# Optimization experiments

Hardware: AMD Instinct MI355X
Metric: run time of the kernel (lower is better)

Reference implementation:

```python
import math
import jax, jax.numpy as jnp
from jax import lax

D_MODEL = 1024
BATCH = 2
SEQ = 8192
DEPTH = 2

CHUNK = 64
Q_BLOCK = 128
ROPE_THETA = 500000.0
EPS = 1e-6

GLA_HEADS = 4
GLA_KEY_DIM = D_MODEL // 2
GLA_VAL_DIM = D_MODEL
GLA_DK = GLA_KEY_DIM // GLA_HEADS
GLA_DV = GLA_VAL_DIM // GLA_HEADS
GLA_LOW_RANK = 16
GLA_GATE_NORMALIZER = 16.0

SSM_D_INNER = 2 * D_MODEL
SSM_HEAD_DIM = 64
SSM_HEADS = SSM_D_INNER // SSM_HEAD_DIM
SSM_GROUPS = 4
SSM_HEADS_PER_GROUP = SSM_HEADS // SSM_GROUPS
SSM_STATE = 128
SSM_CONV_W = 4
SSM_BC_WIDTH = SSM_GROUPS * SSM_STATE
SSM_CONV_DIM = SSM_D_INNER + 2 * SSM_BC_WIDTH

DIFF_HEADS = 8
DIFF_HEAD_DIM = 64
DIFF_V_DIM = 2 * DIFF_HEAD_DIM
DIFF_QK_WIDTH = DIFF_HEADS * 2 * DIFF_HEAD_DIM
DIFF_V_WIDTH = DIFF_HEADS * DIFF_V_DIM
ROT_DIM = DIFF_HEAD_DIM // 4
DIFF_SUBLN_EPS = 1e-5

N_BRANCHES = 3
D_FF = 4 * D_MODEL

IN_SPLITS = (GLA_KEY_DIM, GLA_KEY_DIM, GLA_VAL_DIM, GLA_LOW_RANK, GLA_VAL_DIM,
             SSM_D_INNER, SSM_CONV_DIM, SSM_HEADS,
             DIFF_QK_WIDTH, DIFF_QK_WIDTH, DIFF_V_WIDTH,
             N_BRANCHES * D_MODEL)
IN_COLS = (GLA_KEY_DIM + GLA_KEY_DIM + GLA_VAL_DIM + GLA_LOW_RANK + GLA_VAL_DIM
           + SSM_D_INNER + SSM_CONV_DIM + SSM_HEADS
           + DIFF_QK_WIDTH + DIFF_QK_WIDTH + DIFF_V_WIDTH + N_BRANCHES * D_MODEL)


F32 = jnp.float32


def _rms(x, eps=EPS):
    xf = x.astype(F32)
    return xf * lax.rsqrt(jnp.mean(xf * xf, axis=-1, keepdims=True) + eps)


def rmsnorm(x, g):
    return (_rms(x) * g.astype(F32)).astype(x.dtype)


def _split_points():
    pts = []
    acc = 0
    for s in IN_SPLITS[:-1]:
        acc += s
        pts.append(acc)
    return pts


def segsum(t):
    T = t.shape[-1]
    tr = jnp.broadcast_to(t[..., :, None], t.shape + (T,))
    strict = jnp.tril(jnp.ones((T, T), bool), -1)
    cs = jnp.cumsum(jnp.where(strict, tr, 0.0), axis=-2)
    return jnp.where(jnp.tril(jnp.ones((T, T), bool)), cs, -jnp.inf)


def gla_mixer(q, k, v, gk_low, g_out, w_gk2, b_gk, norm_g):
    bsz, s_len, _ = q.shape
    nc = s_len // CHUNK
    gk = jax.nn.log_sigmoid(gk_low.astype(F32) @ w_gk2.astype(F32) + b_gk.astype(F32)) / GLA_GATE_NORMALIZER

    def to_chunks(t, d):
        return t.astype(F32).reshape(bsz, nc, CHUNK, GLA_HEADS, d).transpose(1, 0, 3, 2, 4)

    qc = to_chunks(q, GLA_DK) * (GLA_DK ** -0.5)
    kc = to_chunks(k, GLA_DK)
    vc = to_chunks(v, GLA_DV)
    bc = jnp.cumsum(to_chunks(gk, GLA_DK), axis=-2)
    causal = jnp.tril(jnp.ones((CHUNK, CHUNK), bool))

    def step(state, inp):
        qi, ki, vi, bi = inp
        o_inter = jnp.einsum('bhcd,bhde->bhce', qi * jnp.exp(bi), state)
        rel = bi[:, :, :, None, :] - bi[:, :, None, :, :]
        decay = jnp.exp(jnp.where(causal[:, :, None], rel, -jnp.inf))
        scores = jnp.einsum('bhid,bhjd,bhijd->bhij', qi, ki, decay)
        o = o_inter + jnp.einsum('bhij,bhje->bhie', scores, vi)
        b_last = bi[:, :, -1:, :]
        state = state * jnp.exp(b_last)[:, :, 0, :, None] + jnp.einsum(
            'bhcd,bhce->bhde', ki * jnp.exp(b_last - bi), vi)
        return state, o

    s0 = jnp.zeros((bsz, GLA_HEADS, GLA_DK, GLA_DV), F32)
    _, o = lax.scan(step, s0, (qc, kc, vc, bc))
    o = o.transpose(1, 0, 3, 2, 4).reshape(bsz, s_len, GLA_HEADS, GLA_DV)
    g = g_out.astype(F32).reshape(bsz, s_len, GLA_HEADS, GLA_DV)
    o = _rms(o) * norm_g.astype(F32) * jax.nn.silu(g)
    return o.reshape(bsz, s_len, GLA_VAL_DIM).astype(q.dtype)


def ssd_mixer(z, xbc, dt_raw, conv_w, conv_b, dt_bias, a_log, d_skip, norm_g):
    bsz, s_len, _ = z.shape
    nc = s_len // CHUNK
    G, R, P, N = SSM_GROUPS, SSM_HEADS_PER_GROUP, SSM_HEAD_DIM, SSM_STATE
    xp = jnp.pad(xbc.astype(F32), ((0, 0), (SSM_CONV_W - 1, 0), (0, 0)))
    conv = conv_b.astype(F32)
    for i in range(SSM_CONV_W):
        conv = conv + xp[:, i:i + s_len, :] * conv_w[i].astype(F32)
    xbc = jax.nn.silu(conv)
    xs = xbc[..., :SSM_D_INNER]
    bm = xbc[..., SSM_D_INNER:SSM_D_INNER + SSM_BC_WIDTH]
    cm = xbc[..., SSM_D_INNER + SSM_BC_WIDTH:]
    dt = jax.nn.softplus(dt_raw.astype(F32) + dt_bias.astype(F32))
    a = -jnp.exp(a_log.astype(F32))

    x_c = xs.reshape(bsz, nc, CHUNK, G, R, P)
    dtc = dt.reshape(bsz, nc, CHUNK, G, R)
    xdt = x_c * dtc[..., None]
    bc = bm.reshape(bsz, nc, CHUNK, G, N)
    cc = cm.reshape(bsz, nc, CHUNK, G, N)
    da = (dtc * a.reshape(G, R)).transpose(0, 3, 4, 1, 2)
    a_cum = jnp.cumsum(da, axis=-1)

    lmat = jnp.exp(segsum(da))
    y_diag = jnp.einsum('bclgn,bcsgn,bgrcls,bcsgrp->bclgrp', cc, bc, lmat, xdt)
    decay_states = jnp.exp(a_cum[..., -1:] - a_cum)
    states = jnp.einsum('bclgn,bgrcl,bclgrp->bcgrpn', bc, decay_states, xdt)
    states = jnp.concatenate([jnp.zeros_like(states[:, :1]), states], axis=1)
    chunk_decay = jnp.exp(segsum(jnp.pad(a_cum[..., -1], ((0, 0), (0, 0), (0, 0), (1, 0)))))
    states = jnp.einsum('bgrzc,bcgrpn->bzgrpn', chunk_decay, states)[:, :-1]
    y_off = jnp.einsum('bclgn,bcgrpn,bgrcl->bclgrp', cc, states, jnp.exp(a_cum))
    y = y_diag + y_off + x_c * d_skip.astype(F32).reshape(G, R)[:, :, None]
    y = y.reshape(bsz, s_len, SSM_D_INNER) * jax.nn.silu(z.astype(F32))
    y = _rms(y.reshape(bsz, s_len, G, SSM_D_INNER // G)).reshape(bsz, s_len, SSM_D_INNER)
    return (y * norm_g.astype(F32)).astype(z.dtype)


def partial_rope(t, cos, sin):
    half = ROT_DIM // 2
    t1 = t[..., :half]
    t2 = t[..., half:ROT_DIM]
    return jnp.concatenate([t1 * cos - t2 * sin, t2 * cos + t1 * sin, t[..., ROT_DIM:]], axis=-1)


def diff_mixer(q, k, v, positions, lq1, lk1, lq2, lk2, norm_g, lambda_init):
    bsz, s_len, _ = q.shape
    nb = s_len // Q_BLOCK
    q = q.astype(F32).reshape(bsz, s_len, DIFF_HEADS, 2, DIFF_HEAD_DIM)
    k = k.astype(F32).reshape(bsz, s_len, DIFF_HEADS, 2, DIFF_HEAD_DIM)
    v = v.astype(F32).reshape(bsz, s_len, DIFF_HEADS, DIFF_V_DIM)
    inv_freq = ROPE_THETA ** (-jnp.arange(0, ROT_DIM, 2, dtype=F32) / ROT_DIM)
    ang = positions.astype(F32)[..., None] * inv_freq
    cos = jnp.cos(ang)[:, :, None, None, :]
    sin = jnp.sin(ang)[:, :, None, None, :]
    q = partial_rope(q, cos, sin)
    k = partial_rope(k, cos, sin)
    lam = (jnp.exp(jnp.sum(lq1.astype(F32) * lk1.astype(F32)))
           - jnp.exp(jnp.sum(lq2.astype(F32) * lk2.astype(F32))) + lambda_init)

    qb = q.reshape(bsz, nb, Q_BLOCK, DIFF_HEADS, 2, DIFF_HEAD_DIM).transpose(1, 0, 3, 4, 2, 5)
    kt = k.transpose(0, 2, 3, 1, 4)
    vt = v.transpose(0, 2, 1, 3)
    key_chunk = jnp.arange(s_len) // CHUNK
    scale = DIFF_HEAD_DIM ** -0.5

    def attend(args):
        q_blk, blk = args
        q_chunk = (blk * Q_BLOCK + jnp.arange(Q_BLOCK)) // CHUNK
        allowed = key_chunk[None, :] <= q_chunk[:, None]
        s = jnp.einsum('bhtqd,bhtkd->bhtqk', q_blk, kt) * scale
        p = jax.nn.softmax(jnp.where(allowed, s, -jnp.inf), axis=-1)
        w = p[:, :, 0] - lam * p[:, :, 1]
        return jnp.einsum('bhqk,bhkd->bhqd', w, vt)

    o = lax.map(attend, (qb, jnp.arange(nb)))
    o = o.transpose(1, 0, 3, 2, 4).reshape(bsz, s_len, DIFF_HEADS, DIFF_V_DIM)
    o = _rms(o, DIFF_SUBLN_EPS) * norm_g.astype(F32) * (1.0 - lambda_init)
    return o.reshape(bsz, s_len, DIFF_V_WIDTH).astype(positions.dtype if False else jnp.result_type(norm_g))


def setup_inputs(seed: int = 0) -> dict:
    key = jax.random.key(seed)
    ks = jax.random.split(key, 32)

    def nrm(k, shape, scale):
        return jax.random.normal(k, shape, F32) * scale

    x = jax.random.normal(ks[0], (BATCH, SEQ, D_MODEL), F32)
    offset = jax.random.randint(ks[1], (BATCH,), 0, 4096, dtype=jnp.int32)
    positions = offset[:, None] + jnp.arange(SEQ, dtype=jnp.int32)[None, :]
    dt = jnp.exp(jax.random.uniform(ks[10], (DEPTH, SSM_HEADS), F32, math.log(1e-3), math.log(1e-1)))
    return {
        'x': x,
        'positions': positions,
        'norm_mix_g': 1.0 + nrm(ks[2], (DEPTH, D_MODEL), 0.01),
        'w_in': nrm(ks[3], (DEPTH, D_MODEL, IN_COLS), D_MODEL ** -0.5),
        'b_gate': nrm(ks[4], (DEPTH, N_BRANCHES * D_MODEL), 0.01),
        'gla_w_gk2': nrm(ks[5], (DEPTH, GLA_LOW_RANK, GLA_KEY_DIM), GLA_LOW_RANK ** -0.5),
        'gla_b_gk': nrm(ks[6], (DEPTH, GLA_KEY_DIM), 0.01),
        'gla_norm_g': 1.0 + nrm(ks[7], (DEPTH, GLA_DV), 0.01),
        'ssm_conv_w': nrm(ks[8], (DEPTH, SSM_CONV_W, SSM_CONV_DIM), SSM_CONV_W ** -0.5),
        'ssm_conv_b': nrm(ks[9], (DEPTH, SSM_CONV_DIM), 0.01),
        'ssm_dt_bias': dt + jnp.log(-jnp.expm1(-dt)),
        'ssm_a_log': jnp.log(jax.random.uniform(ks[11], (DEPTH, SSM_HEADS), F32, 1.0, 16.0)),
        'ssm_d': 1.0 + nrm(ks[12], (DEPTH, SSM_HEADS), 0.01),
        'ssm_norm_g': 1.0 + nrm(ks[13], (DEPTH, SSM_D_INNER), 0.01),
        'diff_lq1': nrm(ks[14], (DEPTH, DIFF_HEAD_DIM), 0.1),
        'diff_lk1': nrm(ks[15], (DEPTH, DIFF_HEAD_DIM), 0.1),
        'diff_lq2': nrm(ks[16], (DEPTH, DIFF_HEAD_DIM), 0.1),
        'diff_lk2': nrm(ks[17], (DEPTH, DIFF_HEAD_DIM), 0.1),
        'diff_norm_g': 1.0 + nrm(ks[18], (DEPTH, DIFF_V_DIM), 0.01),
        'w_br_gla': nrm(ks[19], (DEPTH, GLA_VAL_DIM, D_MODEL), GLA_VAL_DIM ** -0.5),
        'w_br_ssm': nrm(ks[20], (DEPTH, SSM_D_INNER, D_MODEL), SSM_D_INNER ** -0.5),
        'w_br_diff': nrm(ks[21], (DEPTH, DIFF_V_WIDTH, D_MODEL), DIFF_V_WIDTH ** -0.5),
        'w_out': nrm(ks[22], (DEPTH, D_MODEL, D_MODEL), D_MODEL ** -0.5),
        'norm_mlp_g': 1.0 + nrm(ks[23], (DEPTH, D_MODEL), 0.01),
        'w_mlp_up': nrm(ks[24], (DEPTH, D_MODEL, D_FF), D_MODEL ** -0.5),
        'w_mlp_down': nrm(ks[25], (DEPTH, D_FF, D_MODEL), D_FF ** -0.5),
        'norm_final_g': 1.0 + nrm(ks[26], (D_MODEL,), 0.01),
    }


# ... rest of the reference not shown
```

## Files before the change

### kernel.hip

```cpp
#include <hip/hip_runtime.h>
#include <hip/hip_cooperative_groups.h>
#include <cstdio>
#include <cstdint>
namespace cg = cooperative_groups;

#define LAS __attribute__((address_space(3)))
#define DI __device__ __forceinline__
typedef unsigned short bf16_t;
typedef short bf16x8 __attribute__((ext_vector_type(8)));
typedef short s16x4 __attribute__((ext_vector_type(4)));
typedef float f32x4 __attribute__((ext_vector_type(4)));
typedef float f32x16 __attribute__((ext_vector_type(16)));
typedef unsigned u32x4 __attribute__((ext_vector_type(4)));
typedef unsigned u32x2 __attribute__((ext_vector_type(2)));
typedef float f32x2_t __attribute__((ext_vector_type(2)));
typedef __bf16 bf16x2_t __attribute__((ext_vector_type(2)));

DI unsigned pk2(float lo, float hi) { f32x2_t v = {lo, hi}; bf16x2_t b = __builtin_convertvector(v, bf16x2_t); return __builtin_bit_cast(unsigned, b); }
DI bf16_t f2bf(float f) { return (bf16_t)(pk2(f, 0.f) & 0xffffu); }
DI float bf2f(unsigned b) { return __uint_as_float(b << 16); }
DI float bflo(unsigned w) { return __uint_as_float(w << 16); }
DI float bfhi(unsigned w) { return __uint_as_float(w & 0xffff0000u); }
DI f32x4 mfma16(bf16x8 a, bf16x8 b, f32x4 c) { return __builtin_amdgcn_mfma_f32_16x16x32_bf16(a, b, c, 0, 0, 0); }
DI f32x16 mfma32(bf16x8 a, bf16x8 b, f32x16 c) { return __builtin_amdgcn_mfma_f32_32x32x16_bf16(a, b, c, 0, 0, 0); }
// ... 483 lines not shown
}
DI void gla_scan(const Params& p) {
    const int gid = blockIdx.x * 512 + opaque_tid();
    for (int it = gid; it < 65536; it += gridDim.x * 512) {
        const int chain = it >> 13, e = it & 8191, b = chain >> 2, h = chain & 3;
        const int tile = (e >> 6) & 15, lane = e & 63, d0 = 16 * (tile >> 1) + (lane >> 4) * 4;
        f32x4* st = (f32x4*)(p.ws + WS_STG); const float* dec = (const float*)(p.ws + WS_DECG);
        f32x4 run = (f32x4){0.f, 0.f, 0.f, 0.f};
        for (int hb = 0; hb < 4; ++hb) {
            f32x4 u[8];
#pragma unroll
            for (int s = 0; s < 8; ++s) u[s] = st[(size_t)((b * 32 + hb * 8 + s) * 4 + h) * 8192 + e];
            asm volatile("" ::: "memory");
#pragma unroll
            for (int s = 0; s < 8; ++s) { const int un = (b * 32 + hb * 8 + s) * 4 + h; const f32x4 dc = *(const f32x4*)(dec + un * 128 + d0);
                st[(size_t)un * 8192 + e] = run; run = run * dc + u[s]; }
        }
    }
}

constexpr int S_ACUM = 0, S_DTV = 256, S_MISC = 512, S_XDT = 1024, S_XD2 = 10240, S_BN = 19456, S_BT = 36864, S_CN = 55296, S_GL = 72704, S_SB = 81920;
DI float softplusf_(float x) { const float e = __expf(x); return x > 20.f ? x : (x < -10.f ? e : __logf(1.f + e)); }
template <int MODE> DI void ssd_unit(const Params& p, int l, int un, LAS unsigned char* lds) {
    const int tid = opaque_tid(), lane = tid & 63, w = __builtin_amdgcn_readfirstlane(tid >> 6), r16 = lane & 15, quad = lane >> 4;
    const int sc = un >> 5, head = un & 31, g = head >> 3, tok0 = sc * 256;
    unsigned char* ws = p.ws;
    bf16_t* Zb = (bf16_t*)(ws + WS_R + (size_t)(head >> 4) * BLK) + (head & 15) * 64;
    const bf16_t* Xb = (const bf16_t*)(ws + WS_R + (size_t)(2 + (head >> 4)) * BLK) + (head & 15) * 64;
    const bf16_t* BCb = (const bf16_t*)(ws + WS_R + 4 * BLK);
    const float* small = (const float*)(ws + WS_SMALL);
    float* ssq = (float*)(ws + WS_SSQ);
    float* states = (float*)(ws + WS_STS) + (size_t)un * 8192;
    const float* cw = p.in[8] + (size_t)l * 4 * 3072; const float* cbias = p.in[9] + l * 3072;
    const float dtb = p.in[10][l * 32 + head], aneg = -__expf(p.in[11][l * 32 + head]), Dh = p.in[12][l * 32 + head];
    f32x4 st[4];
    if (MODE == 3) {
#pragma unroll
        for (int pb = 0; pb < 4; ++pb) { st[pb] = *(const f32x4*)(states + ((size_t)(w * 4 + pb) * 64 + lane) * 4);
            *(LAS u32x2*)(lds + S_SB + (16 * pb + r16) * 272 + (16 * w + quad * 4) * 2) = (u32x2){pk2(st[pb][0], st[pb][1]), pk2(st[pb][2], st[pb][3])}; }
    } else {
#pragma unroll
        for (int pb = 0; pb < 4; ++pb) st[pb] = (f32x4){0.f, 0.f, 0.f, 0.f};
    }
    const int px = tid & 63, tq = tid >> 6;
    float wx[4];
#pragma unroll
    for (int i = 0; i < 4; ++i) wx[i] = cw[i * 3072 + head * 64 + px];
    const float bx = cbias[head * 64 + px];
    float atot = 0.f;
    for (int j = 0; j < 4; ++j) {
        const int t0 = tok0 + 64 * j, s0 = t0 & (SEQ - 1);
        if (w == 0) {
            const float dt = softplusf_(small[(size_t)(t0 + lane) * 64 + 16 + head] + dtb);
            float cs = dt * aneg;
#pragma unroll
            for (int o = 1; o < 64; o <<= 1) { const float v = __shfl_up(cs, o); if (lane >= o) cs += v; }
            ((LAS float*)(lds + S_ACUM))[lane] = cs; ((LAS float*)(lds + S_DTV))[lane] = dt;
            if (lane == 63) ((LAS float*)(lds + S_MISC))[0] = cs;
        }
        __syncthreads();
        const float alast = ((const LAS float*)(lds + S_MISC))[0];
        atot += alast;
        {
            float xv[11];
#pragma unroll
            for (int k = 0; k < 11; ++k) { const int tt = tq * 8 - 3 + k; xv[k] = (s0 + tt >= 0) ? bf2f(Xb[(size_t)(t0 + tt) * 1024 + px]) : 0.f; }
            unsigned a1[4], a2[4]; float e1[2], e2[2];
#pragma unroll
            for (int i = 0; i < 8; ++i) { const int t = tq * 8 + i;
                const float cv = bx + xv[i] * wx[0] + xv[i + 1] * wx[1] + xv[i + 2] * wx[2] + xv[i + 3] * wx[3];
                const float xd = siluf_(cv) * ((const LAS float*)(lds + S_DTV))[t];
                e1[i & 1] = xd; e2[i & 1] = xd * __expf(alast - ((const LAS float*)(lds + S_ACUM))[t]);
                if (i & 1) { a1[i >> 1] = pk2(e1[0], e1[1]); a2[i >> 1] = pk2(e2[0], e2[1]); } }
            *(LAS u32x4*)(lds + S_XDT + px * 144 + tq * 16) = (u32x4){a1[0], a1[1], a1[2], a1[3]};
            *(LAS u32x4*)(lds + S_XD2 + px * 144 + tq * 16) = (u32x4){a2[0], a2[1], a2[2], a2[3]};
        }
        {
            const bf16_t* BCc = (const bf16_t*)(ws + WS_STG);
#pragma unroll
            for (int i = 0; i < 2; ++i) { const int pid = tid + 512 * i, c8 = pid >> 6, t = pid & 63;
                const u32x4 v = *(const u32x4*)(BCc + (size_t)(t0 + t) * 1024 + g * 128 + c8 * 8);
                if (MODE == 3) *(LAS u32x4*)(lds + S_BN + t * 272 + c8 * 16) = v;
                LAS bf16_t* bt = (LAS bf16_t*)(lds + S_BT) + (c8 * 8) * 72 + t;
#pragma unroll
                for (int e = 0; e < 4; ++e) { bt[(2 * e) * 72] = (bf16_t)(v[e] & 0xffffu); bt[(2 * e + 1) * 72] = (bf16_t)(v[e] >> 16); }
                if (MODE == 3) { const u32x4 cv = *(const u32x4*)(BCc + (size_t)(t0 + t) * 1024 + 512 + g * 128 + c8 * 8); *(LAS u32x4*)(lds + S_CN + t * 272 + c8 * 16) = cv; } }
        }
        __syncthreads();
        if (MODE == 3) {
            f32x4 y[2];
#pragma unroll
            for (int e = 0; e < 2; ++e) { const int x = 2 * w + e, tb = x >> 2, sb = x & 3;
                f32x4 a = (f32x4){0.f, 0.f, 0.f, 0.f};
                if (sb <= tb) a = mm16<4>(a, lds + S_BN + sb * 16 * 272, 272, lds + S_CN + tb * 16 * 272, 272, lane);
                const int t = 16 * tb + r16, sb0 = 16 * sb + quad * 4;
                const float act = ((const LAS float*)(lds + S_ACUM))[t], dtt = ((const LAS float*)(lds + S_DTV))[t];
                float v[4];
#pragma unroll
                for (int jj = 0; jj < 4; ++jj) { const int s = sb0 + jj; float val = 0.f;
                    if (s <= t) val = a[jj] * __expf(act - ((const LAS float*)(lds + S_ACUM))[s]);
                    if (s == t) val += Dh * __builtin_amdgcn_rcpf(dtt);
                    v[jj] = val; }
                *(LAS u32x2*)(lds + S_GL + t * 144 + sb0 * 2) = (u32x2){pk2(v[0], v[1]), pk2(v[2], v[3])};
                const int pb = sb;
                y[e] = mm16<4>((f32x4){0.f, 0.f, 0.f, 0.f}, lds + S_SB + pb * 16 * 272, 272, lds + S_CN + tb * 16 * 272, 272, lane);
                y[e] = y[e] * __expf(act);
            }
            __syncthreads();
            u32x2 zin[2];
#pragma unroll
            for (int e = 0; e < 2; ++e) { const int x = 2 * w + e; zin[e] = *(const u32x2*)(Zb + (size_t)(t0 + 16 * (x >> 2) + r16) * 1024 + 16 * (x & 3) + quad * 4); }
            asm volatile("" ::: "memory");
#pragma unroll
            for (int e = 0; e < 2; ++e) { const int x = 2 * w + e, tb = x >> 2, pb = x & 3;
                y[e] = mm16<2>(y[e], lds + S_XDT + pb * 16 * 144, 144, lds + S_GL + tb * 16 * 144, 144, lane);
                const int t = 16 * tb + r16; bf16_t* zp = Zb + (size_t)(t0 + t) * 1024 + 16 * pb + quad * 4;
                const u32x2 zw = zin[e];
                f32x4 r; r[0] = y[e][0] * siluf_(bflo(zw.x)); r[1] = y[e][1] * siluf_(bfhi(zw.x)); r[2] = y[e][2] * siluf_(bflo(zw.y)); r[3] = y[e][3] * siluf_(bfhi(zw.y));
                float ss = r[0] * r[0] + r[1] * r[1] + r[2] * r[2] + r[3] * r[3];
                ss += __shfl_xor(ss, 16); ss += __shfl_xor(ss, 32);
                if (quad == 0) atomicAdd(ssq + (size_t)(t0 + t) * 4 + g, ss);
                *(u32x2*)zp = (u32x2){pk2(r[0], r[1]), pk2(r[2], r[3])}; }
        }
        {
            const float da = __expf(alast);
#pragma unroll
            for (int pb = 0; pb < 4; ++pb) { st[pb] = st[pb] * da;
                st[pb] = mm16<2>(st[pb], lds + S_BT + w * 16 * 144, 144, lds + S_XD2 + pb * 16 * 144, 144, lane);
                if (MODE == 3) *(LAS u32x2*)(lds + S_SB + (16 * pb + r16) * 272 + (16 * w + quad * 4) * 2) = (u32x2){pk2(st[pb][0], st[pb][1]), pk2(st[pb][2], st[pb][3])}; }
        }
        __syncthreads();
    }
    if (MODE == 1) {
#pragma unroll
        for (int pb = 0; pb < 4; ++pb) *(f32x4*)(states + ((size_t)(w * 4 + pb) * 64 + lane) * 4) = st[pb];
        if (tid == 0) ((float*)(ws + WS_DECS))[un] = __expf(atot);
    }
}

DI void conv_bc(const Params& p, int l) {
    const bf16_t* BC = (const bf16_t*)(p.ws + WS_R + 4 * BLK); bf16_t* O = (bf16_t*)(p.ws + WS_STG);
    const float* cw = p.in[8] + (size_t)l * 4 * 3072 + 2048; const float* cb = p.in[9] + l * 3072 + 2048;
    const int gt = blockIdx.x * 512 + opaque_tid();
    for (int it = gt; it < 1024 * 256; it += gridDim.x * 512) {
        const int c = it & 1023, r0 = (it >> 10) * 64;
        const float w0 = cw[c], w1 = cw[3072 + c], w2 = cw[2 * 3072 + c], w3 = cw[3 * 3072 + c], b = cb[c];
        float xin[67];
        const bool hist = (r0 & (SEQ - 1)) != 0;
#pragma unroll
        for (int i = 0; i < 67; ++i) xin[i] = (i >= 3 || hist) ? bf2f(BC[(size_t)(r0 - 3 + i) * 1024 + c]) : 0.f;
        asm volatile("" ::: "memory");
#pragma unroll
        for (int i = 0; i < 64; ++i) { const float cv = b + xin[i] * w0 + xin[i + 1] * w1 + xin[i + 2] * w2 + xin[i + 3] * w3; O[(size_t)(r0 + i) * 1024 + c] = f2bf(siluf_(cv)); }
    }
}

constexpr int L_ACUM = 0, L_DTV = 1024, L_TOT = 2048, L_XD2 = 2304, L_BT = 36096;
DI void ssd_local(const Params& p, int l, int un, LAS unsigned char* lds) {
    const int tid = opaque_tid(), lane = tid & 63, w = __builtin_amdgcn_readfirstlane(tid >> 6);
    const int sc = un >> 5, head = un & 31, g = head >> 3, tok0 = sc * 256, s0 = tok0 & (SEQ - 1);
    unsigned char* ws = p.ws;
    const bf16_t* Xb = (const bf16_t*)(ws + WS_R + (size_t)(2 + (head >> 4)) * BLK) + (head & 15) * 64;
    const bf16_t* BCc = (const bf16_t*)(ws + WS_STG);
    const float* small = (const float*)(ws + WS_SMALL);
    float* states = (float*)(ws + WS_STS) + (size_t)un * 8192;
    const float* cw = p.in[8] + (size_t)l * 4 * 3072; const float* cbias = p.in[9] + l * 3072;
    const float dtb = p.in[10][l * 32 + head], aneg = -__expf(p.in[11][l * 32 + head]);
    if (w < 4) {
        const int t = w * 64 + lane; const float dt = softplusf_(small[(size_t)(tok0 + t) * 64 + 16 + head] + dtb);
        float cs = dt * aneg;
#pragma unroll
        for (int o = 1; o < 64; o <<= 1) { const float v = __shfl_up(cs, o); if (lane >= o) cs += v; }
        ((LAS float*)(lds + L_ACUM))[t] = cs; ((LAS float*)(lds + L_DTV))[t] = dt;
        if (lane == 63) ((LAS float*)(lds + L_TOT))[w] = cs;
    }
    __syncthreads();
    const float t0_ = ((const LAS float*)(lds + L_TOT))[0], t1_ = ((const LAS float*)(lds + L_TOT))[1], t2_ = ((const LAS float*)(lds + L_TOT))[2], t3_ = ((const LAS float*)(lds + L_TOT))[3];
    const float atot = t0_ + t1_ + t2_ + t3_;
    {
        const int px = tid & 63, tq = tid >> 6;
        float wx[4];
#pragma unroll
        for (int i = 0; i < 4; ++i) wx[i] = cw[i * 3072 + head * 64 + px];
        const float bx = cbias[head * 64 + px];
        const float offq = (tq >= 6) ? t0_ + t1_ + t2_ : (tq >= 4) ? t0_ + t1_ : (tq >= 2) ? t0_ : 0.f;
#pragma unroll
        for (int c4 = 0; c4 < 4; ++c4) { const int tb = tq * 32 + c4 * 8;
            float xv[11];
#pragma unroll
            for (int k = 0; k < 11; ++k) { const int tt = tb - 3 + k; xv[k] = (s0 + tt >= 0) ? bf2f(Xb[(size_t)(tok0 + tt) * 1024 + px]) : 0.f; }
            unsigned a2[4]; float e2[2];
#pragma unroll
            for (int i = 0; i < 8; ++i) { const int t = tb + i;
                const float cv = bx + xv[i] * wx[0] + xv[i + 1] * wx[1] + xv[i + 2] * wx[2] + xv[i + 3] * wx[3];
                e2[i & 1] = siluf_(cv) * ((const LAS float*)(lds + L_DTV))[t] * __expf(atot - offq - ((const LAS float*)(lds + L_ACUM))[t]);
                if (i & 1) a2[i >> 1] = pk2(e2[0], e2[1]); }
            *(LAS u32x4*)(lds + L_XD2 + px * 528 + tb * 2) = (u32x4){a2[0], a2[1], a2[2], a2[3]}; }
    }
#pragma unroll
    for (int i = 0; i < 8; ++i) { const int pid = tid + 512 * i, c8 = pid >> 8, t = pid & 255;
        const u32x4 v = *(const u32x4*)(BCc + (size_t)(tok0 + t) * 1024 + g * 128 + c8 * 8);
        LAS bf16_t* bt = (LAS bf16_t*)(lds + L_BT) + (c8 * 8) * 264 + t;
#pragma unroll
        for (int e = 0; e < 4; ++e) { bt[(2 * e) * 264] = (bf16_t)(v[e] & 0xffffu); bt[(2 * e + 1) * 264] = (bf16_t)(v[e] >> 16); } }
    __syncthreads();
#pragma unroll
    for (int pb = 0; pb < 4; ++pb) { const f32x4 st = mm16<8>((f32x4){0.f, 0.f, 0.f, 0.f}, lds + L_BT + w * 16 * 528, 528, lds + L_XD2 + pb * 16 * 528, 528, lane);
        *(f32x4*)(states + ((size_t)(w * 4 + pb) * 64 + lane) * 4) = st; }
    if (tid == 0) ((float*)(ws + WS_DECS))[un] = __expf(atot);
    __syncthreads();
}
DI void ssd_scan(const Params& p) {
    const int gid = blockIdx.x * 512 + opaque_tid();
    for (int it = gid; it < 131072; it += gridDim.x * 512) {
        const int chain = it >> 11, e = it & 2047, b = chain >> 5, head = chain & 31;
        f32x4* st = (f32x4*)(p.ws + WS_STS); const float* dec = (const float*)(p.ws + WS_DECS);
        f32x4 run = (f32x4){0.f, 0.f, 0.f, 0.f};
        for (int hb = 0; hb < 4; ++hb) {
            f32x4 u[8];
#pragma unroll
            for (int s = 0; s < 8; ++s) u[s] = st[(size_t)((b * 32 + hb * 8 + s) * 32 + head) * 2048 + e];
            asm volatile("" ::: "memory");
#pragma unroll
            for (int s = 0; s < 8; ++s) { const int un = (b * 32 + hb * 8 + s) * 32 + head; const float dc = dec[un];
                st[(size_t)un * 2048 + e] = run; run = run * dc + u[s]; }
        }
    }
}

typedef short v4i16_t __attribute__((ext_vector_type(4)));
DI s16x4 vtr(const LAS unsigned char* p) { return __builtin_bit_cast(s16x4, __builtin_amdgcn_ds_read_tr16_b64_v4i16((LAS v4i16_t*)p)); }
constexpr int A_K = 0, A_V = 34816, A_X = 0, A_Y = 65536, A_NG = 100352;
DI void attn_unit(const Params& p, int b, int h, int qb, float lam, float oscale, LAS unsigned char* lds) {
    const int tid = opaque_tid(), lane = tid & 63, w = __builtin_amdgcn_readfirstlane(tid >> 6), rg = w & 3, sub = w >> 2, q = lane & 31, hh = lane >> 5;
    bf16_t* Qd = (bf16_t*)(p.ws + WS_R + 4 * BLK); const bf16_t* Kd = (const bf16_t*)(p.ws + WS_R + 5 * BLK); const bf16_t* Vd = (const bf16_t*)(p.ws + WS_R + 6 * BLK);
    const int tok0 = b * SEQ + qb * 128;
    bf16x8 qf[4];
    { const bf16_t* qp = Qd + (size_t)(tok0 + rg * 32 + q) * 1024 + h * 128 + sub * 64 + hh * 8;
#pragma unroll
      for (int ks = 0; ks < 4; ++ks) qf[ks] = *(const bf16x8*)(qp + ks * 16); }
    const int NT = 2 * qb + 2;
    u32x4 kr[2], vr[2];
    const int prow = tid >> 4, pc16 = tid & 15;
#define ATT_LOAD(t) do { _Pragma("unroll") for (int i_ = 0; i_ < 2; ++i_) { const size_t off_ = (size_t)(b * SEQ + (t) * 64 + prow + 32 * i_) * 1024 + h * 128 + pc16 * 8; \
        kr[i_] = *(const u32x4*)(Kd + off_); vr[i_] = *(const u32x4*)(Vd + off_); } } while (0)
#define ATT_STORE(buf) do { _Pragma("unroll") for (int i_ = 0; i_ < 2; ++i_) { const int o_ = (buf) * 17408 + (prow + 32 * i_) * 272 + pc16 * 16; \
        *(LAS u32x4*)(lds + A_K + o_) = kr[i_]; *(LAS u32x4*)(lds + A_V + (buf) * 18432 + (prow + 32 * i_) * 288 + pc16 * 16) = vr[i_]; } } while (0)
    f32x16 o[4];
#pragma unroll
    for (int db = 0; db < 4; ++db)
#pragma unroll
        for (int i = 0; i < 16; ++i) o[db][i] = 0.f;
    float m_run = -1e30f, l_run = 0.f;
    const float C2 = 0.18033688011112042f;
    ATT_LOAD(0); ATT_STORE(0); ATT_LOAD(1);
    __syncthreads();
    const int i16 = lane & 15, blk = (lane >> 4) & 1;
    for (int t = 0; t < NT; ++t) {
        if (t + 1 < NT) ATT_STORE((t + 1) & 1);
        if (t + 2 < NT) ATT_LOAD(t + 2);
        if (t <= 2 * qb + (rg >> 1)) {
            const LAS unsigned char* Kb = lds + A_K + (t & 1) * 17408; const LAS unsigned char* Vb = lds + A_V + (t & 1) * 18432;
            f32x16 s0, s1;
#pragma unroll
            for (int i = 0; i < 16; ++i) { s0[i] = 0.f; s1[i] = 0.f; }
#pragma unroll
            for (int ks = 0; ks < 4; ++ks) { const LAS unsigned char* kp = Kb + q * 272 + (sub * 64 + ks * 16 + hh * 8) * 2;
                s0 = mfma32(*(const LAS bf16x8*)kp, qf[ks], s0); s1 = mfma32(*(const LAS bf16x8*)(kp + 32 * 272), qf[ks], s1); }
            float mx = fmaxf(s0[0], s1[0]);
#pragma unroll
            for (int i = 1; i < 16; ++i) mx = fmaxf(mx, fmaxf(s0[i], s1[i]));
            mx = fmaxf(mx, __shfl_xor(mx, 32));
            const float m_new = fmaxf(m_run, mx), negm = -m_new * C2;
            if (__any(m_new > m_run)) {
                const float alpha = __builtin_amdgcn_exp2f((m_run - m_new) * C2);
                l_run *= alpha;
#pragma unroll
                for (int db = 0; db < 4; ++db)
#pragma unroll
                    for (int i = 0; i < 16; ++i) o[db][i] *= alpha;
            }
            float sum = 0.f;
#pragma unroll
            for (int i = 0; i < 16; ++i) { s0[i] = __builtin_amdgcn_exp2f(fmaf(s0[i], C2, negm)); s1[i] = __builtin_amdgcn_exp2f(fmaf(s1[i], C2, negm)); sum += s0[i] + s1[i]; }
            l_run += sum; m_run = m_new;
            bf16x8 pf[2][2];
#pragma unroll
            for (int s = 0; s < 2; ++s) {
                pf[0][s] = __builtin_bit_cast(bf16x8, (u32x4){pk2(s0[8 * s], s0[8 * s + 1]), pk2(s0[8 * s + 2], s0[8 * s + 3]), pk2(s0[8 * s + 4], s0[8 * s + 5]), pk2(s0[8 * s + 6], s0[8 * s + 7])});
                pf[1][s] = __builtin_bit_cast(bf16x8, (u32x4){pk2(s1[8 * s], s1[8 * s + 1]), pk2(s1[8 * s + 2], s1[8 * s + 3]), pk2(s1[8 * s + 4], s1[8 * s + 5]), pk2(s1[8 * s + 6], s1[8 * s + 7])}); }
#pragma unroll
            for (int kb = 0; kb < 2; ++kb)
#pragma unroll
                for (int s = 0; s < 2; ++s) { const LAS unsigned char* vp = Vb + (32 * kb + 16 * s + 4 * hh + (i16 >> 2)) * 288 + blk * 32 + (i16 & 3) * 8;
#pragma unroll
                    for (int db = 0; db < 4; ++db) { const s16x4 lo = vtr(vp + db * 64), hi = vtr(vp + db * 64 + 8 * 288);
                        const bf16x8 vf = (bf16x8){lo[0], lo[1], lo[2], lo[3], hi[0], hi[1], hi[2], hi[3]};
                        o[db] = mfma32(vf, pf[kb][s], o[db]); } }
        }
        __syncthreads();
    }
#undef ATT_LOAD
#undef ATT_STORE
    const float l_tot = l_run + __shfl_xor(l_run, 32);
    LAS float* X = (LAS float*)(lds + A_X) + rg * 4096;
    if (sub == 1) { const float inv = lam / l_tot;
// ... 202 lines not shown
        if (step == 100) { const size_t row = (size_t)b * SEQ; bf16_t* xb = (bf16_t*)(ws + WS_XB);
            for (int c = tid; c < 1024; c += 512) { p.out[row * 1024 + c] = src[c]; xb[row * 1024 + c] = f2bf(src[c]); }
            if (tid == 0) ((float*)(ws + WS_ROWSQ))[2 * T + row] = tot; }
        __syncthreads();
    } else if (step == 8) {
        const float* up = (const float*)(ws + SB_UP) + b * 4096; float* hh = (float*)(ws + SB_HH) + b * 4096;
        for (int c = tid; c < 4096; c += 512) { const float r = fmaxf(up[c], 0.f); hh[c] = r * r; }
        for (int c = tid; c < 1024; c += 512) ((float*)(ws + SB_X1))[b * 1024 + c] = ((const float*)(ws + SB_XM))[b * 1024 + c];
    }
}
DI void side_phase(const Params& p, int l, int k, LAS unsigned char* lds) {
    unsigned char* ws = p.ws; const int bid = blockIdx.x;
    if (l == 0) {
        if (k == 0) side_init(p);
        else if (k == 1) { gemv2((float*)(ws + SB_PROJ), 14384, (const float*)(ws + SB_HN), 64 * 1024, p.in[3], INC, 1024, INC, 128); side_kv(p); }
        else if (k == 2) { if (bid < 2) side_mixers(p, bid, lds); }
        else if (k == 3) { float* br = (float*)(ws + SB_BR); const float* y = (const float*)(ws + SB_Y);
            gemv2(br, 3072, y, 4096, p.in[19], 1024, 1024, 1024, 128); gemv2(br + 1024, 3072, y + 1024, 4096, p.in[20], 1024, 2048, 1024, 128); gemv2(br + 2048, 3072, y + 3072, 4096, p.in[21], 1024, 1024, 1024, 128); }
        else if (k == 4) { if (bid < 2) side_glue(p, 4, bid, lds); }
        else if (k == 5) gemv2((float*)(ws + SB_XM), 1024, (const float*)(ws + SB_MIX), 1024, p.in[22], 1024, 1024, 1024, 128);
        else if (k == 6) { if (bid < 2) side_glue(p, 6, bid, lds); }
        else if (k == 7) gemv2((float*)(ws + SB_UP), 4096, (const float*)(ws + SB_H2), 1024, p.in[24], 4096, 1024, 4096, 128);
        else if (k == 8) { if (bid < 2) side_glue(p, 8, bid, lds); }
        else if (k == 9) gemv2((float*)(ws + SB_X1), 1024, (const float*)(ws + SB_HH), 4096, p.in[25], 1024, 4096, 1024, 128);
    } else {
        if (k == 0) { if (bid < 2) side_glue(p, 100, bid, lds); }
        else if (k == 1) gemv2((float*)(ws + SB_QK1), 1024, (const float*)(ws + SB_HN1), 1024, p.in[3] + (size_t)1024 * INC, INC, 1024, 1024, 128);
    }
}


DI void grid_bar(unsigned* ctr, unsigned target) {
    asm volatile("s_waitcnt vmcnt(0)" ::: "memory");
    __syncthreads();
    if (threadIdx.x == 0) {
        __builtin_amdgcn_fence(__ATOMIC_RELEASE, "agent");
        asm volatile("s_waitcnt vmcnt(0)" ::: "memory");
        __hip_atomic_fetch_add(ctr, 1u, __ATOMIC_RELAXED, __HIP_MEMORY_SCOPE_AGENT);
        while (__hip_atomic_load(ctr, __ATOMIC_RELAXED, __HIP_MEMORY_SCOPE_AGENT) < target) __builtin_amdgcn_s_sleep(8);
        __builtin_amdgcn_fence(__ATOMIC_ACQUIRE, "agent");
        asm volatile("s_waitcnt vmcnt(0)" ::: "memory");
    }
    __syncthreads();
}


#define XB_TMO      128
#define XB_XCNT(j)  (256  + 64 * (j))
#define XB_XSUB(j)  (1280 + 64 * (j))
#define XB_XGEN(j)  (2304 + 64 * (j))
#define XB_TOP      3328
#define XB_TOPGEN   3392
#define XCD_BAR_WORDS 3456
#define XB_SPIN_CAP (1u << 22)
DI unsigned xb_ld(unsigned* p)              { return __hip_atomic_load(p, __ATOMIC_RELAXED, __HIP_MEMORY_SCOPE_AGENT); }
DI unsigned xb_add(unsigned* p, unsigned v) { return __hip_atomic_fetch_add(p, v, __ATOMIC_RELAXED, __HIP_MEMORY_SCOPE_AGENT); }
DI unsigned xb_xcc_id() { return (unsigned)__builtin_amdgcn_s_getreg((3 << 11) | 20) & 0xFu; }
#define XB_SPIN(cond, bar) do { unsigned _sp = 0; while (cond) { __builtin_amdgcn_s_sleep(1); \
    if ((++_sp & 255u) == 0u) { if (xb_ld(&(bar)[XB_TMO])) break; if (_sp > XB_SPIN_CAP) { atomicAdd(&(bar)[XB_TMO], 1u); break; } } } } while (0)
DI void xcd_barrier_complete(unsigned* bar, unsigned x, unsigned& nloc, unsigned& nx) {
    const unsigned G = gridDim.x;
    unsigned sum, cnt, mine, sp = 0u;
    for (;;) {
        sum = 0u; cnt = 0u; mine = 0u;
#pragma unroll
        for (unsigned j = 0; j < 16; ++j) { const unsigned c = xb_ld(&bar[XB_XCNT(j)]); sum += c; cnt += (c > 0u) ? 1u : 0u; mine = (j == x) ? c : mine; }
        if (sum == G) break;
        __builtin_amdgcn_s_sleep(1);
        if ((++sp & 255u) == 0u) { if (xb_ld(&bar[XB_TMO])) break; if (sp > XB_SPIN_CAP) { atomicAdd(&bar[XB_TMO], 1u); break; } }
    }
    nloc = mine > 0u ? mine : 1u; nx = cnt > 0u ? cnt : 1u;
}
DI void xcd_barrier(unsigned* bar, volatile LAS unsigned* st) {
    asm volatile("s_waitcnt vmcnt(0)" ::: "memory");
    __syncthreads();
    if (threadIdx.x == 0) {
        const unsigned x = xb_xcc_id();
        __builtin_amdgcn_s_waitcnt(0);
        unsigned nloc = st[0], nx = st[1];
        if (nloc == 0u) { xcd_barrier_complete(bar, x, nloc, nx); st[0] = nloc; st[1] = nx; }
        const unsigned old = xb_add(&bar[XB_XSUB(x)], 1u);
        const unsigned gen = old / nloc;
        if (old + 1u == (gen + 1u) * nloc) {
            __builtin_amdgcn_fence(__ATOMIC_RELEASE, "agent");
            asm volatile("s_waitcnt vmcnt(0)" ::: "memory");
            const unsigned og = xb_add(&bar[XB_TOP], 1u);
            const unsigned tg = og / nx;
            if (og + 1u == (tg + 1u) * nx) xb_add(&bar[XB_TOPGEN], 1u);
            else XB_SPIN(xb_ld(&bar[XB_TOPGEN]) == tg, bar);
            __builtin_amdgcn_fence(__ATOMIC_ACQUIRE, "agent");
            xb_add(&bar[XB_XGEN(x)], 1u);
            asm volatile("s_waitcnt vmcnt(0)" ::: "memory");
        } else {
            XB_SPIN(xb_ld(&bar[XB_XGEN(x)]) == gen, bar);
            __builtin_amdgcn_fence(__ATOMIC_ACQUIRE, "agent");
            asm volatile("s_waitcnt vmcnt(0)" ::: "memory");
        }
    }
    __syncthreads();
}

constexpr int NPHASE = 31, PPL = 15;
#ifndef PH_MASK
#define PH_MASK 0xFFFFFFFFu
#endif
#define EN(k_) ((PH_MASK >> (k_)) & 1u)
constexpr int LDS_BYTES = 147456;
template <bool COOP> __global__ void __launch_bounds__(512, 2) mk(Params p) {
    extern __shared__ __attribute__((aligned(16))) unsigned char lds_raw[];
    LAS unsigned char* lds = (LAS unsigned char*)lds_raw;
    unsigned char* ws = p.ws;
    float* rowsq = (float*)(ws + WS_ROWSQ);
    bf16_t* xb = (bf16_t*)(ws + WS_XB); bf16_t* mixb = (bf16_t*)(ws + WS_MIXB); bf16_t* R = (bf16_t*)(ws + WS_R);
    const unsigned char* wt = ws + WS_WT;
    const int G = gridDim.x, bid = blockIdx.x;
    volatile LAS unsigned* xst = (volatile LAS unsigned*)(lds + LDS_BYTES - 16);
    if (threadIdx.x == 0) { xst[0] = 0u; xst[1] = 0u; (void)xb_add((unsigned*)(ws + WS_BAR) + XB_XCNT(xb_xcc_id()), 1u); }
    __syncthreads();
    const int vcu = (G % 8 == 0) ? (bid % 8) * (G / 8) + bid / 8 : bid;
    for (int ph = p.ph_lo; ph < p.ph_hi; ++ph) {
        if (ph == 30) { final_norm(p); }
        else {
            const int l = ph / PPL, k = ph % PPL;
            if (EN(0) && k == 0) phase_prep(p, l, lds);
            else if (k == 1 || k == 6) {
                const bool gd = (k == 1);
                pg8::Gemm g{xb, (const bf16_t*)(wt + (gd ? WT_GD : WT_S)), T, gd ? 8448 : 6144, 1024, 1024, 1024};
                pg8::StaticOrder S; S.init(T, g.N, G, bid);
                EpiIn E{R, rowsq + (2 * l) * T, (float*)(ws + WS_SMALL), gd ? 32 : -1, gd ? 3 : 5, gd ? 7 : -1,
                        p.in[4] + l * 3072 + (gd ? 0 : 1024), p.in[4] + l * 3072 + 2048};
                pg8::gemm_phase(lds, g, S, E);
            }
            else if (EN(2) && k == 2) { rope_pass(p); for (int un = vcu; un < 256; un += G) gla_unit<1>(p, l, un, lds); }
            else if (EN(3) && k == 3) { gla_scan(p); attn_phase(p, l, lds, vcu); }
            else if (EN(4) && k == 4) { for (int un = vcu; un < 256; un += G) gla_unit<3>(p, l, un, lds); }
            else if (k == 5 || k == 11) {
                const int nrun = (k == 5) ? 2 : 4;
                for (int r = 0; r < nrun; ++r) {
                    pg8::Gemm g; EpiMix E;
                    if (k == 5) {
                        g = pg8::Gemm{R + (size_t)(r == 0 ? 2 : 4) * (BLK / 2), (const bf16_t*)(wt + (r == 0 ? WT_GLA : WT_DIFF)), T, 1024, 1024, 1024, 1024};
                        E = EpiMix{mixb, R + (size_t)(r == 0 ? 3 : 7) * (BLK / 2), nullptr, 0, r == 0 ? 1 : 0};
                    } else {
                        g = pg8::Gemm{R + (size_t)(r >> 1) * (BLK / 2) + (r & 1) * 512, (const bf16_t*)(wt + WT_SSM) + r * 512, T, 1024, 512, 1024, 2048};
                        E = EpiMix{mixb, R + (size_t)5 * (BLK / 2), (const float*)(ws + WS_SSQ), r, 0};
                    }
                    pg8::StaticOrder S; S.init(T, 1024, G, bid);
                    pg8::gemm_phase(lds, g, S, E);
                }
            }
            else if (k == 7) { conv_bc(p, l); }
            else if (k == 8) { for (int un = vcu; un < 2048; un += G) ssd_local(p, l, un, lds); }
            else if (k == 9) { ssd_scan(p); }
            else if (k == 10) { for (int un = vcu; un < 2048; un += G) ssd_unit<3>(p, l, un, lds); }
            else if (k == 12 || k == 14) {
                const bool dn = (k == 14);
                pg8::Gemm g{dn ? R : mixb, (const bf16_t*)(wt + (dn ? WT_DOWN : WT_OUT)), T, 1024, dn ? 4096 : 1024, dn ? 4096 : 1024, dn ? 4096 : 1024};
                pg8::StaticOrder S; S.init(T, 1024, G, bid);
                EpiRes E{(l == 0 && !dn) ? p.in[0] : p.out, p.out, xb, rowsq + (2 * l + (dn ? 2 : 1)) * T};
                pg8::gemm_phase(lds, g, S, E);
            }
            else if (k == 13) {
                pg8::Gemm g{xb, (const bf16_t*)(wt + WT_UP), T, 4096, 1024, 1024, 1024};
                pg8::StaticOrder S; S.init(T, 4096, G, bid);
                EpiUp E{R, rowsq + (2 * l + 1) * T};
                pg8::gemm_phase(lds, g, S, E);
            }
        }
        if (ph < 30) side_phase(p, ph / PPL, ph % PPL, lds);
        if (COOP) { if (ph + 1 < p.ph_hi) { if (p.ph_hi < 0) cg::this_grid().sync();
            xcd_barrier((unsigned*)(ws + WS_BAR), xst); } }
    }
}

extern "C" void kernel_launch(void* const* d_in, const int* in_sizes, int n_in, void* d_out, int out_size, void* d_ws, size_t ws_size, hipStream_t stream) {
    static int grid = 0;
    if (grid == 0) {
        if (n_in != 27 || out_size != T * 1024 || ws_size < WS_END) { fprintf(stderr, "kernel_launch: unexpected shapes/ws (n_in %d out %d ws %zu need %zu)\n", n_in, out_size, ws_size, (size_t)WS_END); grid = -1; return; }
        int dev = 0, cus = 0, per_cu = 0;
        (void)hipGetDevice(&dev); (void)hipDeviceGetAttribute(&cus, hipDeviceAttributeMultiprocessorCount, dev);
        (void)hipFuncSetAttribute((const void*)mk<true>, hipFuncAttributeMaxDynamicSharedMemorySize, LDS_BYTES);
        (void)hipOccupancyMaxActiveBlocksPerMultiprocessor(&per_cu, (const void*)mk<true>, 512, LDS_BYTES);
        if (per_cu < 1) fprintf(stderr, "kernel_launch: occupancy query says %d blocks/CU\n", per_cu);
        (void)hipGetLastError();
        grid = cus;
    }
    if (grid < 0) return;
    Params p{};
    for (int i = 0; i < 27; ++i) p.in[i] = (const float*)d_in[i];
    p.out = (float*)d_out; p.ws = (unsigned char*)d_ws;
    p.ph_lo = 0; p.ph_hi = NPHASE;
    (void)hipMemsetAsync((unsigned char*)d_ws + WS_BAR, 0, 16384, stream);
    void* args[] = {&p};
    hipError_t e = hipLaunchCooperativeKernel((const void*)mk<true>, dim3(grid), dim3(512), args, LDS_BYTES, stream);
    if (e != hipSuccess) fprintf(stderr, "cooperative launch failed: %s (grid %d)\n", hipGetErrorString(e), grid);
}
```

Measured before the change: 5.285 ms.

## Process two SSD heads per work unit sharing B/C tiles in LDS

Replaces the per-head SSD output unit with a variant where each 512-thread block handles two heads of the same group, splitting waves into two groups of four. The B and C chunk tiles (shared across heads in a group) are loaded and transposed into LDS once and reused by both heads, halving the number of work units. This cuts redundant global loads of B/C and per-unit overhead, at the cost of larger LDS usage and more barriers per chunk that couple both heads.

```diff
diff --git a/kernel.hip b/kernel.hip
--- a/kernel.hip
+++ b/kernel.hip
@@ -659,6 +659,114 @@
         asm volatile("" ::: "memory");
 #pragma unroll
         for (int i = 0; i < 64; ++i) { const float cv = b + xin[i] * w0 + xin[i + 1] * w1 + xin[i + 2] * w2 + xin[i + 3] * w3; O[(size_t)(r0 + i) * 1024 + c] = f2bf(siluf_(cv)); }
+    }
+}
+
+
+constexpr int H2_GRP = 46080, H2_ACUM = 0, H2_DTV = 256, H2_MISC = 512, H2_XDT = 1024, H2_XD2 = 10240, H2_GL = 19456, H2_SB = 28672, H2_BN = 92160, H2_BT = 109568, H2_CN = 128000;
+DI void ssd_unit2(const Params& p, int l, int un, LAS unsigned char* lds) {
+    const int tid = opaque_tid(), lane = tid & 63, w = __builtin_amdgcn_readfirstlane(tid >> 6), r16 = lane & 15, quad = lane >> 4;
+    const int gI = w >> 2, wl = w & 3, tl = tid & 255;
+    const int sc = un >> 4, head = 2 * (un & 15) + gI, g = head >> 3, tok0 = sc * 256;
+    unsigned char* ws = p.ws;
+    LAS unsigned char* gl = lds + gI * H2_GRP;
+    bf16_t* Zb = (bf16_t*)(ws + WS_R + (size_t)(head >> 4) * BLK) + (head & 15) * 64;
+    const bf16_t* Xb = (const bf16_t*)(ws + WS_R + (size_t)(2 + (head >> 4)) * BLK) + (head & 15) * 64;
+    const bf16_t* BCc = (const bf16_t*)(ws + WS_STG);
+    const float* small = (const float*)(ws + WS_SMALL);
+    float* ssq = (float*)(ws + WS_SSQ);
+    const float* states = (const float*)(ws + WS_STS) + (size_t)(sc * 32 + head) * 8192;
+    const float* cw = p.in[8] + (size_t)l * 4 * 3072; const float* cbias = p.in[9] + l * 3072;
+    const float dtb = p.in[10][l * 32 + head], aneg = -__expf(p.in[11][l * 32 + head]), Dh = p.in[12][l * 32 + head];
+    f32x4 st[2][4];
+#pragma unroll
+    for (int nbl = 0; nbl < 2; ++nbl)
+#pragma unroll
+        for (int pb = 0; pb < 4; ++pb) { const int nbk = 2 * wl + nbl; st[nbl][pb] = *(const f32x4*)(states + ((size_t)(nbk * 4 + pb) * 64 + lane) * 4);
+            *(LAS u32x2*)(gl + H2_SB + (16 * pb + r16) * 272 + (16 * nbk + quad * 4) * 2) = (u32x2){pk2(st[nbl][pb][0], st[nbl][pb][1]), pk2(st[nbl][pb][2], st[nbl][pb][3])}; }
+    const int px = tl & 63, tq = tl >> 6;
+    float wx[4];
+#pragma unroll
+    for (int i = 0; i < 4; ++i) wx[i] = cw[i * 3072 + head * 64 + px];
+    const float bx = cbias[head * 64 + px];
+    for (int j = 0; j < 4; ++j) {
+        const int t0 = tok0 + 64 * j, s0 = t0 & (SEQ - 1);
+        if (wl == 0) {
+            const float dt = softplusf_(small[(size_t)(t0 + lane) * 64 + 16 + head] + dtb);
+            float cs = dt * aneg;
+#pragma unroll
+            for (int o = 1; o < 64; o <<= 1) { const float v = __shfl_up(cs, o); if (lane >= o) cs += v; }
+            ((LAS float*)(gl + H2_ACUM))[lane] = cs; ((LAS float*)(gl + H2_DTV))[lane] = dt;
+            if (lane == 63) ((LAS float*)(gl + H2_MISC))[0] = cs;
+        }
+        __syncthreads();
+        const float alast = ((const LAS float*)(gl + H2_MISC))[0];
+        {
+            float xv[19];
+#pragma unroll
+            for (int k = 0; k < 19; ++k) { const int tt = tq * 16 - 3 + k; xv[k] = (s0 + tt >= 0) ? bf2f(Xb[(size_t)(t0 + tt) * 1024 + px]) : 0.f; }
+            unsigned a1[8], a2[8]; float e1[2], e2[2];
+#pragma unroll
+            for (int i = 0; i < 16; ++i) { const int t = tq * 16 + i;
+                const float cv = bx + xv[i] * wx[0] + xv[i + 1] * wx[1] + xv[i + 2] * wx[2] + xv[i + 3] * wx[3];
+                const float xd = siluf_(cv) * ((const LAS float*)(gl + H2_DTV))[t];
+                e1[i & 1] = xd; e2[i & 1] = xd * __expf(alast - ((const LAS float*)(gl + H2_ACUM))[t]);
+                if (i & 1) { a1[i >> 1] = pk2(e1[0], e1[1]); a2[i >> 1] = pk2(e2[0], e2[1]); } }
+            *(LAS u32x4*)(gl + H2_XDT + px * 144 + tq * 32) = (u32x4){a1[0], a1[1], a1[2], a1[3]}; *(LAS u32x4*)(gl + H2_XDT + px * 144 + tq * 32 + 16) = (u32x4){a1[4], a1[5], a1[6], a1[7]};
+            *(LAS u32x4*)(gl + H2_XD2 + px * 144 + tq * 32) = (u32x4){a2[0], a2[1], a2[2], a2[3]}; *(LAS u32x4*)(gl + H2_XD2 + px * 144 + tq * 32 + 16) = (u32x4){a2[4], a2[5], a2[6], a2[7]};
+        }
+#pragma unroll
+        for (int i = 0; i < 2; ++i) { const int pid = tid + 512 * i, c8 = pid >> 6, t = pid & 63;
+            const u32x4 v = *(const u32x4*)(BCc + (size_t)(t0 + t) * 1024 + g * 128 + c8 * 8);
+            *(LAS u32x4*)(lds + H2_BN + t * 272 + c8 * 16) = v;
+            LAS bf16_t* bt = (LAS bf16_t*)(lds + H2_BT) + (c8 * 8) * 72 + t;
+#pragma unroll
+            for (int e = 0; e < 4; ++e) { bt[(2 * e) * 72] = (bf16_t)(v[e] & 0xffffu); bt[(2 * e + 1) * 72] = (bf16_t)(v[e] >> 16); }
+            const u32x4 cv = *(const u32x4*)(BCc + (size_t)(t0 + t) * 1024 + 512 + g * 128 + c8 * 8); *(LAS u32x4*)(lds + H2_CN + t * 272 + c8 * 16) = cv; }
+        __syncthreads();
+        f32x4 y[4];
+        const int tb = wl, t = 16 * tb + r16;
+        const float act = ((const LAS float*)(gl + H2_ACUM))[t], dtt = ((const LAS float*)(gl + H2_DTV))[t];
+#pragma unroll
+        for (int e = 0; e < 4; ++e) { const int sb = e;
+            f32x4 a = (f32x4){0.f, 0.f, 0.f, 0.f};
+            if (sb <= tb) a = mm16<4>(a, lds + H2_BN + sb * 16 * 272, 272, lds + H2_CN + tb * 16 * 272, 272, lane);
+            const int sb0 = 16 * sb + quad * 4;
+            float v[4];
+#pragma unroll
+            for (int jj = 0; jj < 4; ++jj) { const int s = sb0 + jj; float val = 0.f;
+                if (s <= t) val = a[jj] * __expf(act - ((const LAS float*)(gl + H2_ACUM))[s]);
+                if (s == t) val += Dh * __builtin_amdgcn_rcpf(dtt);
+                v[jj] = val; }
+            *(LAS u32x2*)(gl + H2_GL + t * 144 + sb0 * 2) = (u32x2){pk2(v[0], v[1]), pk2(v[2], v[3])};
+            y[e] = mm16<4>((f32x4){0.f, 0.f, 0.f, 0.f}, gl + H2_SB + e * 16 * 272, 272, lds + H2_CN + tb * 16 * 272, 272, lane);
+            y[e] = y[e] * __expf(act);
+        }
+        __syncthreads();
+        u32x2 zin[4];
+#pragma unroll
+        for (int e = 0; e < 4; ++e) zin[e] = *(const u32x2*)(Zb + (size_t)(t0 + t) * 1024 + 16 * e + quad * 4);
+        asm volatile("" ::: "memory");
+#pragma unroll
+        for (int e = 0; e < 4; ++e) { const int pb = e;
+            y[e] = mm16<2>(y[e], gl + H2_XDT + pb * 16 * 144, 144, gl + H2_GL + tb * 16 * 144, 144, lane);
+            bf16_t* zp = Zb + (size_t)(t0 + t) * 1024 + 16 * pb + quad * 4;
+            const u32x2 zw = zin[e];
+            f32x4 r; r[0] = y[e][0] * siluf_(bflo(zw.x)); r[1] = y[e][1] * siluf_(bfhi(zw.x)); r[2] = y[e][2] * siluf_(bflo(zw.y)); r[3] = y[e][3] * siluf_(bfhi(zw.y));
+            float ss = r[0] * r[0] + r[1] * r[1] + r[2] * r[2] + r[3] * r[3];
+            ss += __shfl_xor(ss, 16); ss += __shfl_xor(ss, 32);
+            if (quad == 0) atomicAdd(ssq + (size_t)(t0 + t) * 4 + g, ss);
+            *(u32x2*)zp = (u32x2){pk2(r[0], r[1]), pk2(r[2], r[3])}; }
+        {
+            const float da = __expf(alast);
+#pragma unroll
+            for (int nbl = 0; nbl < 2; ++nbl)
+#pragma unroll
+                for (int pb = 0; pb < 4; ++pb) { const int nbk = 2 * wl + nbl; st[nbl][pb] = st[nbl][pb] * da;
+                    st[nbl][pb] = mm16<2>(st[nbl][pb], lds + H2_BT + nbk * 16 * 144, 144, gl + H2_XD2 + pb * 16 * 144, 144, lane);
+                    *(LAS u32x2*)(gl + H2_SB + (16 * pb + r16) * 272 + (16 * nbk + quad * 4) * 2) = (u32x2){pk2(st[nbl][pb][0], st[nbl][pb][1]), pk2(st[nbl][pb][2], st[nbl][pb][3])}; }
+        }
+        __syncthreads();
     }
 }
 
@@ -1167,7 +1275,7 @@
             else if (k == 7) { conv_bc(p, l); }
             else if (k == 8) { for (int un = vcu; un < 2048; un += G) ssd_local(p, l, un, lds); }
             else if (k == 9) { ssd_scan(p); }
-            else if (k == 10) { for (int un = vcu; un < 2048; un += G) ssd_unit<3>(p, l, un, lds); }
+            else if (k == 10) { for (int un = vcu; un < 1024; un += G) ssd_unit2(p, l, un, lds); }
             else if (k == 12 || k == 14) {
                 const bool dn = (k == 14);
                 pg8::Gemm g{dn ? R : mixb, (const bf16_t*)(wt + (dn ? WT_DOWN : WT_OUT)), T, 1024, dn ? 4096 : 1024, dn ? 4096 : 1024, dn ? 4096 : 1024};
```

Result: faster. 5.067 ms (-4.1%).
